# Optimization experiments

Hardware: AMD Instinct MI355X
Metric: run time of the kernel (lower is better)

## Reference

```python
import math
import jax, jax.numpy as jnp
from jax import lax

D_MODEL = 1024
BATCH = 32
SEQ = 256
DEPTH = 4
DEC_BATCH = 2
DEC_SEQ = 2048
PAST_LEN = 512

GRID_W = 64
N_BRANCH = 4
BRANCH_W = D_MODEL // 2
SSM_GROUP = 16
SSM_GROUPS = BRANCH_W // SSM_GROUP
SSM_STATE = 64
FFT_GROUPS = 4
FFT_GW = BRANCH_W // FFT_GROUPS
MLA_HEADS = 8
NOPE_DIM = 64
ROPE_DIM = 32
V_DIM = BRANCH_W // MLA_HEADS
QK_DIM = NOPE_DIM + ROPE_DIM
Q_RANK = 3 * D_MODEL // 8
KV_RANK = D_MODEL // 4
ROPE_THETA = 10000.0
CONV_W = 3
D_FF = -(-8 * D_MODEL // (3 * 256)) * 256
Q_BLOCK = 128
EPS = 1e-6

OFF_SSM = 0
OFF_FFT = OFF_SSM + BRANCH_W
OFF_CQ = OFF_FFT + BRANCH_W
OFF_CKV = OFF_CQ + Q_RANK
OFF_KPE = OFF_CKV + KV_RANK
OFF_CONV = OFF_KPE + ROPE_DIM
IN_COLS = OFF_CONV + 3 * BRANCH_W


def rms_norm(x, g):
    xf = x.astype(jnp.float32)
    y = xf * lax.rsqrt(jnp.mean(xf * xf, axis=-1, keepdims=True) + EPS)
    return (y * g.astype(jnp.float32)).astype(x.dtype)


def modulation(cond, w_ada, b_ada):
    m = jax.nn.silu(cond) @ w_ada + b_ada
    return jnp.split(m[:, None, :], 6, axis=-1)


def axial_rope(n_tok):
    rows = n_tok // GRID_W
    row = jnp.repeat(jnp.arange(rows, dtype=jnp.float32), GRID_W)
    col = jnp.tile(jnp.arange(GRID_W, dtype=jnp.float32), rows)
    n_freq = ROPE_DIM // 4
    inv = ROPE_THETA ** (-jnp.arange(n_freq, dtype=jnp.float32) / n_freq)
    ang = jnp.concatenate([row[:, None] * inv, col[:, None] * inv], axis=-1)
    return jnp.cos(ang), jnp.sin(ang)


def apply_rope(x, cos, sin):
    xf = x.astype(jnp.float32).reshape(x.shape[:-1] + (ROPE_DIM // 2, 2))
    xe, xo = xf[..., 0], xf[..., 1]
    c, s = cos[:, None, :], sin[:, None, :]
    out = jnp.stack([xe * c - xo * s, xe * s + xo * c], axis=-1)
    return out.reshape(x.shape).astype(x.dtype)


def attention(q, k, v):
    b, lq, h, dk = q.shape
    nb = lq // Q_BLOCK
    qb = q.reshape(b, nb, Q_BLOCK, h, dk).transpose(1, 0, 2, 3, 4)
    scale = dk ** -0.5

    def one_block(qblk):
        s = jnp.einsum('bqhd,bkhd->bhqk', qblk, k).astype(jnp.float32) * scale
        p = jax.nn.softmax(s, axis=-1).astype(v.dtype)
        return jnp.einsum('bhqk,bkhd->bqhd', p, v)

    o = lax.map(one_block, qb)
    return o.transpose(1, 0, 2, 3, 4).reshape(b, lq, h, v.shape[-1])


def mla_queries(c_q, q_a_norm_g, w_uq, q_norm_g, rope_cs):
    b, l, _ = c_q.shape
    q = (rms_norm(c_q, q_a_norm_g) @ w_uq).reshape(b, l, MLA_HEADS, QK_DIM)
    q = rms_norm(q, q_norm_g)
    if rope_cs is not None:
        q = jnp.concatenate([q[..., :NOPE_DIM], apply_rope(q[..., NOPE_DIM:], *rope_cs)], axis=-1)
    return q


def mla_keys_values(ckv_n, k_pe, w_ukv, k_norm_g, rope_cs):
    b, l, _ = ckv_n.shape
    kv = (ckv_n @ w_ukv).reshape(b, l, MLA_HEADS, NOPE_DIM + V_DIM)
    k_nope, v = kv[..., :NOPE_DIM], kv[..., NOPE_DIM:]
    k_rot = jnp.broadcast_to(k_pe[:, :, None, :], (b, l, MLA_HEADS, ROPE_DIM)).astype(k_nope.dtype)
    k = rms_norm(jnp.concatenate([k_nope, k_rot], axis=-1), k_norm_g)
    if rope_cs is not None:
        k = jnp.concatenate([k[..., :NOPE_DIM], apply_rope(k[..., NOPE_DIM:], *rope_cs)], axis=-1)
    return k, v


def _cplx_affine_combine(e1, e2):
    a1r, a1i, b1r, b1i = e1
    a2r, a2i, b2r, b2i = e2
    return (a2r * a1r - a2i * a1i,
            a2r * a1i + a2i * a1r,
            a2r * b1r - a2i * b1i + b2r,
            a2r * b1i + a2i * b1r + b2i)


def ssm_scan(uf, h0, lam_re, lam_im, log_dt, b_re, b_im, c_re, c_im, reverse):
    f32 = jnp.float32
    lam_re, lam_im = lam_re.astype(f32), lam_im.astype(f32)
    dt = jnp.exp(log_dt.astype(f32))[:, None]
    mag = jnp.exp(lam_re * dt)
    a_re, a_im = mag * jnp.cos(lam_im * dt), mag * jnp.sin(lam_im * dt)
    den = lam_re * lam_re + lam_im * lam_im
    f_re = ((a_re - 1.0) * lam_re + a_im * lam_im) / den
    f_im = (a_im * lam_re - (a_re - 1.0) * lam_im) / den
    b_re, b_im = b_re.astype(f32), b_im.astype(f32)
    bb_re = f_re[..., None] * b_re - f_im[..., None] * b_im
    bb_im = f_re[..., None] * b_im + f_im[..., None] * b_re
    x_re = jnp.einsum('blgc,gpc->blgp', uf, bb_re)
    x_im = jnp.einsum('blgc,gpc->blgp', uf, bb_im)
    a_re_t = jnp.broadcast_to(a_re, x_re.shape)
    a_im_t = jnp.broadcast_to(a_im, x_re.shape)
    acc_re, acc_im, h_re, h_im = lax.associative_scan(
        _cplx_affine_combine, (a_re_t, a_im_t, x_re, x_im), axis=1, reverse=reverse)
    if h0 is not None:
        s_re, s_im = h0[..., 0][:, None], h0[..., 1][:, None]
        h_re, h_im = (h_re + acc_re * s_re - acc_im * s_im,
                      h_im + acc_re * s_im + acc_im * s_re)
    y = (jnp.einsum('blgp,gcp->blgc', h_re, c_re.astype(f32))
         - jnp.einsum('blgp,gcp->blgc', h_im, c_im.astype(f32)))
    end = 0 if reverse else -1
    final = jnp.stack([h_re[:, end], h_im[:, end]], axis=-1)
    return y, final


def s5_branch(u, h0, lam_re, lam_im, log_dt, b_re, b_im, c_re, c_im, d_skip, w_glu):
    b, l, _ = u.shape
    uf = u.astype(jnp.float32).reshape(b, l, SSM_GROUPS, SSM_GROUP)
    ys, finals = [], []
    for d, rev in ((0, False), (1, True)):
        init = None if h0 is None else h0[:, d].astype(jnp.float32)
        y_d, h_d = ssm_scan(uf, init, lam_re[d], lam_im[d], log_dt[d], b_re[d], b_im[d],
                            c_re[d], c_im[d], rev)
        ys.append(y_d)
        finals.append(h_d)
    y = ys[0] + ys[1] + uf * d_skip.astype(jnp.float32).reshape(SSM_GROUPS, SSM_GROUP)
    y = jax.nn.gelu(y.reshape(b, l, BRANCH_W)).astype(u.dtype)
    y = y * jax.nn.sigmoid(y @ w_glu)
    return y, jnp.stack(finals, axis=1).astype(u.dtype)


def fourier_branch(u):
    b, l, _ = u.shape
    ug = u.astype(jnp.float32).reshape(b, l, FFT_GROUPS, FFT_GW)
    f = jnp.fft.fft2(ug, axes=(1, 3), norm='ortho')
    return jnp.real(f).reshape(b, l, BRANCH_W).astype(u.dtype)


def short_conv(z, conv_w):
    rhs = conv_w[:, None, :].astype(z.dtype)
    return lax.conv_general_dilated(z, rhs, window_strides=(1,), padding=((1, 1),),
                                    dimension_numbers=('NWC', 'WIO', 'NWC'),
                                    feature_group_count=z.shape[-1])


def mixer(xn, lp, ctx, rope_cs):
    b, l, _ = xn.shape
    z = xn @ lp['w_in']
    u_ssm = z[..., OFF_SSM:OFF_SSM + BRANCH_W]
    u_fft = z[..., OFF_FFT:OFF_FFT + BRANCH_W]
    c_q = z[..., OFF_CQ:OFF_CQ + Q_RANK]
    c_kv = z[..., OFF_CKV:OFF_CKV + KV_RANK]
    k_pe = z[..., OFF_KPE:OFF_KPE + ROPE_DIM]
    h_in = z[..., OFF_CONV:OFF_CONV + BRANCH_W]
    g_b = z[..., OFF_CONV + BRANCH_W:OFF_CONV + 2 * BRANCH_W]
    g_c = z[..., OFF_CONV + 2 * BRANCH_W:OFF_CONV + 3 * BRANCH_W]

    ckv_n = rms_norm(c_kv, lp['kv_a_norm_g'])
    q = mla_queries(c_q, lp['q_a_norm_g'], lp['w_uq'], lp['q_norm_g'], rope_cs)
    k, v = mla_keys_values(ckv_n, k_pe, lp['w_ukv'], lp['k_norm_g'], rope_cs)
    if ctx is None:
        h0 = None
    else:
        ckv_ctx, kpe_ctx, h0 = ctx
        k_c, v_c = mla_keys_values(ckv_ctx, kpe_ctx, lp['w_ukv'], lp['k_norm_g'], None)
        k = jnp.concatenate([k, k_c.astype(k.dtype)], axis=1)
        v = jnp.concatenate([v, v_c.astype(v.dtype)], axis=1)
    y_attn = attention(q, k, v).reshape(b, l, MLA_HEADS * V_DIM)

    y_ssm, ssm_final = s5_branch(u_ssm, h0, lp['ssm_lam_re'], lp['ssm_lam_im'], lp['ssm_log_dt'],
                                 lp['ssm_b_re'], lp['ssm_b_im'], lp['ssm_c_re'], lp['ssm_c_im'],
                                 lp['ssm_d'], lp['w_glu'])
    y_fft = fourier_branch(u_fft)
    y_conv = g_b * short_conv(g_c * h_in, lp['conv_w'])

    branches = jnp.stack([y_ssm, y_fft, y_attn.astype(y_ssm.dtype), y_conv], axis=2)
    proj = jnp.einsum('blkw,kwd->blkd', branches, lp['w_branch'])
    gates = jax.nn.sigmoid(xn @ lp['w_gate'] + lp['b_gate']).reshape(b, l, N_BRANCH, D_MODEL)
    out = jnp.sum(gates * proj, axis=2) @ lp['w_out']
    return out, ckv_n, k_pe, ssm_final


def swiglu(xn, w_ffn_in, w_ffn_out):
    gu = xn @ w_ffn_in
    g, u = gu[..., :D_FF], gu[..., D_FF:]
    return (jax.nn.silu(g) * u) @ w_ffn_out


def layer(x, cond, lp, ctx, rope_cs):
    sh_m, sc_m, g_m, sh_f, sc_f, g_f = modulation(cond, lp['w_ada'], lp['b_ada'])
    xn = rms_norm(x, lp['norm_mix_g']) * (1 + sc_m) + sh_m
    mix, ckv_n, k_pe, ssm_final = mixer(xn, lp, ctx, rope_cs)
    x = x + g_m * mix
    xn = rms_norm(x, lp['norm_ffn_g']) * (1 + sc_f) + sh_f
    x = x + g_f * swiglu(xn, lp['w_ffn_in'], lp['w_ffn_out'])
    return x, ckv_n, k_pe, ssm_final


def setup_inputs(seed: int = 0) -> dict:
    key = jax.random.key(seed)
    ks = iter(jax.random.split(key, 48))
    f32 = jnp.float32

    def nrm(shape, scale):
        return jax.random.normal(next(ks), shape, f32) * scale

    n_idx = jnp.arange(SSM_STATE, dtype=f32)
    sdir = (DEPTH, 2, SSM_GROUPS)
    return {
        'x_prompt': nrm((BATCH, SEQ, D_MODEL), 1.0),
        'x_sample': nrm((DEC_BATCH, DEC_SEQ, D_MODEL), 1.0),
        'cache_ckv': nrm((DEC_BATCH, DEPTH, PAST_LEN, KV_RANK), 1.0),
        'cache_kpe': nrm((DEC_BATCH, DEPTH, PAST_LEN, ROPE_DIM), 1.0),
        'state_ssm': nrm((DEC_BATCH, DEPTH, 2, SSM_GROUPS, SSM_STATE, 2), 0.1),
        'c': nrm((DEC_BATCH, D_MODEL), 1.0),
        'c_ctx': nrm((D_MODEL,), 1.0),
        'norm_mix_g': 1.0 + nrm((DEPTH, D_MODEL), 0.02),
        'norm_ffn_g': 1.0 + nrm((DEPTH, D_MODEL), 0.02),
        'w_ada': nrm((DEPTH, D_MODEL, 6 * D_MODEL), 0.5 * D_MODEL ** -0.5),
# ... rest of the reference not shown
```

## Files before the change

kernel.hip:

```cpp
#include <hip/hip_runtime.h>
#include <hip/hip_cooperative_groups.h>
#include <cstdio>
#include <cstdint>
namespace cg = cooperative_groups;

#define DI __device__ __forceinline__
#define LAS __attribute__((address_space(3)))
typedef unsigned short bf16_t;
typedef short bf16x8 __attribute__((ext_vector_type(8)));
typedef float f32x4 __attribute__((ext_vector_type(4)));
typedef float f32x2 __attribute__((ext_vector_type(2)));
typedef float f32x16 __attribute__((ext_vector_type(16)));
typedef unsigned u32x4 __attribute__((ext_vector_type(4)));
typedef unsigned u32x2 __attribute__((ext_vector_type(2)));
typedef __bf16 bf16x2_t __attribute__((ext_vector_type(2)));

#ifndef N_LAUNCH_MODE
#define N_LAUNCH_MODE 0
#endif

constexpr int DM = 1024, NCTX = 8192, NLAT = 4096, MTOK = 12288, MKV = 13312, NLAYER = 4;
constexpr int ZLD = 3328, NG1 = 7424, DFF = 2816;
constexpr int OFF_FFT = 512, OFF_CQ = 1024, OFF_CKV = 1408, OFF_KPE = 1664, OFF_HIN = 1696, OFF_GB = 2208, OFF_GC = 2720;
constexpr float EPS = 1e-6f;
constexpr int NTHREADS = 512, NWAVES = 8;
constexpr int LDS_BYTES = 131072 + 16;

constexpr size_t al256(size_t x) { return (x + 255) & ~(size_t)255; }
constexpr size_t WT_G1 = 0;
constexpr size_t WT_UQ = WT_G1 + (size_t)NG1 * 1024 * 2;
constexpr size_t WT_UKN = WT_UQ + (size_t)768 * 384 * 2;
constexpr size_t WT_UV = WT_UKN + (size_t)512 * 256 * 2;
constexpr size_t WT_GLU = WT_UV + (size_t)512 * 256 * 2;
constexpr size_t WT_BR = WT_GLU + (size_t)512 * 512 * 2;
constexpr size_t WT_OUT = WT_BR + (size_t)4 * 1024 * 512 * 2;
constexpr size_t WT_FIN = WT_OUT + (size_t)1024 * 1024 * 2;
constexpr size_t WT_FOUT = WT_FIN + (size_t)5632 * 1024 * 2;
constexpr size_t WS_Z = al256(WT_FOUT + (size_t)1024 * 2816 * 2);
constexpr size_t WS_GATES = WS_Z + (size_t)MTOK * ZLD * 2;
constexpr size_t WS_XN = WS_GATES + (size_t)MTOK * 4096 * 2;
constexpr size_t WS_CQN = WS_XN + (size_t)MTOK * 1024 * 2;
constexpr size_t WS_CKVN = WS_CQN + (size_t)MTOK * 384 * 2;
constexpr size_t WS_QRAW = WS_CKVN + (size_t)MKV * 256 * 2;
constexpr size_t WS_KNOPE = WS_QRAW + (size_t)MTOK * 768 * 2;
constexpr size_t WS_VT = WS_KNOPE + (size_t)MKV * 512 * 2;
constexpr size_t WS_K = WS_VT + (size_t)512 * MKV * 2;
constexpr size_t WS_PQT = WS_K + (size_t)MKV * 768 * 2;
constexpr size_t PQT_LAT_EL = (size_t)512 * 16384;
constexpr size_t WS_BR = WS_PQT + (size_t)512 * 24576 * 2;
constexpr size_t WS_YPRE = WS_CQN;
constexpr size_t WS_X = WS_BR + (size_t)4 * MTOK * 512 * 2;
constexpr size_t WS_DCH = WS_X + (size_t)MTOK * 1024 * 4;
constexpr size_t WS_DCTX = WS_DCH + (size_t)1024 * 512 * 2;
constexpr size_t WS_DLAT = WS_DCTX + (size_t)256 * 512 * 2;
constexpr size_t WS_MOD = WS_DLAT + (size_t)2048 * 4096 * 2;
constexpr size_t WS_ROPE = al256(WS_MOD + (size_t)4 * 3 * 6144 * 4);
constexpr size_t WS_SSMA = WS_ROPE + (size_t)2048 * 32 * 4;
constexpr size_t WS_BBC = WS_SSMA + (size_t)256 * 64 * 4 * 4;
constexpr size_t WS_CCAT = WS_BBC + (size_t)256 * 128 * 16 * 2;
constexpr size_t WS_CST = WS_CCAT + (size_t)256 * 16 * 128 * 2;
constexpr size_t WS_BAR = WS_CST + (size_t)2 * 2 * 32 * 8 * 128 * 4;
constexpr size_t WS_FT = WS_BAR + 16384;
constexpr size_t WS_END = WS_FT + (size_t)NLAT * 512 * 2;

constexpr size_t OUT_CKV = (size_t)MTOK * 1024, OUT_KPE = OUT_CKV + (size_t)32 * 4 * 256 * 256, OUT_SSM = OUT_KPE + (size_t)32 * 4 * 256 * 32;

DI unsigned pk2(float a, float b) { f32x2 v = {a, b}; bf16x2_t r = __builtin_convertvector(v, bf16x2_t); return __builtin_bit_cast(unsigned, r); }
DI float bflo(unsigned u) { return __uint_as_float(u << 16); }
DI float bfhi(unsigned u) { return __uint_as_float(u & 0xffff0000u); }
DI float sigmoidf_(float x) { return __builtin_amdgcn_rcpf(1.f + __builtin_amdgcn_exp2f(-1.44269504f * x)); }
DI float siluf_(float x) { return x * sigmoidf_(x); }
DI float geluf_(float x) { const float y = 0.7978845608f * (x + 0.044715f * x * x * x); return x * sigmoidf_(2.f * y); }
DI float wave_sum(float v) {
#pragma unroll
    for (int o = 1; o < 64; o <<= 1) v += __shfl_xor(v, o);
    return v;
}
DI void keep(const bf16x8& v) { asm volatile("" :: "v"(v)); }
DI void opaque16(f32x16& v) { asm volatile("" : "+v"(v)); }
DI void opaque4(f32x4& v) { asm volatile("" : "+v"(v)); }
DI float xmax32(float v) { const unsigned uu = __float_as_uint(v); const u32x2 r = __builtin_amdgcn_permlane32_swap(uu, uu, false, false); return fmaxf(__uint_as_float(r[0]), __uint_as_float(r[1])); }
DI int cond_of(int r) { return r < NCTX ? 0 : 1 + ((r - NCTX) >> 11); }

namespace pg8 {
constexpr int BM = 256, BK = 64, HALF = 128, HTB = HALF * BK * 2, STAGE_BYTES = 8 * HTB, NXCD = 8, WGM = 8;
DI int lds_byte(int r, int c) { const int st = (r >> 4) * 2 + (c >> 5), rr = r & 15, cc = c & 31, ob = rr * 64 + cc * 2; return st * 1024 + (ob ^ (((ob >> 9) & 1) << 5)); }
DI void stage_rc(int b, int& R, int& C) { const int st = b / 1024, sb = b % 1024, swz = sb ^ (((sb >> 9) & 1) << 5); R = (st >> 1) * 16 + swz / 64; C = (st & 1) * 32 + (swz % 64) / 2; }
DI int perm32(int rho) { const int n = rho >> 4, i = rho & 15; return 8 * (i >> 2) + 4 * n + (i & 3); }

struct Unit { int pm, pn, z; };
struct Sched {
    const char* A; const char* B; size_t azs, bzs;
    int lda, ldb, K, nM, nN, nZ, kind, G, c;
    DI bool next(int i, Unit& u) const {
        const int nwg = nM * nN;
        if (kind == 2) {
            const long L = (long)(i / nZ) * G + c; if (L >= nwg) return false;
            u.z = i % nZ; u.pm = (int)L / nN; u.pn = (int)L % nN; return true;
        }
        const long L = (long)i * G + c;
        if (kind == 1) { if (L >= (long)nwg * nZ) return false; u.z = (int)(L / nwg); const int r = (int)(L % nwg); u.pm = r / nN; u.pn = r % nN; return true; }
        if (L >= nwg) return false;
        int wgid = (int)L; { const int q = nwg / NXCD, r = nwg % NXCD, xcd = wgid % NXCD, off = wgid / NXCD; wgid = (xcd < r ? xcd * (q + 1) : r * (q + 1) + (xcd - r) * q) + off; }
        const int nig = WGM * nN, gid = wgid / nig, fm = gid * WGM, gsz = (nM - fm) < WGM ? (nM - fm) : WGM;
        u.pm = fm + ((wgid % nig) % gsz); u.pn = (wgid % nig) / gsz; u.z = 0; return true;
    }
    DI const char* aptr(const Unit& u) const { return A + (size_t)u.z * azs + (size_t)u.pm * (size_t)(BM * 2) * lda; }
    DI const char* bptr(const Unit& u) const { return B + (size_t)u.z * bzs + (size_t)u.pn * (size_t)(BM * 2) * ldb; }
};

template <class Epi>
DI void gemm_phase(LAS unsigned char* lds, const Sched& S, const Epi& E) {
    int tid = threadIdx.x; asm volatile("" : "+v"(tid));
    const int wid = __builtin_amdgcn_readfirstlane(tid >> 6), lane = tid & 63, wr = wid >> 2, wc = wid & 3, fr = lane & 15, fq = lane >> 4;
    const int K = S.K, nt = K / BK;
    unsigned voffA[2], voffB[2];
#pragma unroll
    for (int i = 0; i < 2; ++i) { int R, C; stage_rc(tid * 16 + i * 8192, R, C); const int Rb = E.perm ? ((R & ~31) + perm32(R & 31)) : R;
        voffA[i] = (unsigned)(R * S.lda + C) * 2u; voffB[i] = (unsigned)(Rb * S.ldb + C) * 2u; }
    const size_t kstep = (size_t)(BK * 2);
    const size_t hstepA = (size_t)HALF * S.lda * 2, hstepB = (size_t)HALF * S.ldb * 2;
    const unsigned ldsw = (unsigned)wid * 1024u;
    const int aoff = lds_byte(wr * 64 + fr, fq * 8), boff = lds_byte(wc * 32 + fr, fq * 8);
#define PG8_SA(b, h) (((b) * 2 + (h)) * HTB)
#define PG8_SB(b, h) ((4 + (b) * 2 + (h)) * HTB)
#define PG8_STAGE(bufoff, gbase, voff) do { _Pragma("unroll") for (int _i = 0; _i < 2; ++_i) \
        __builtin_amdgcn_global_load_lds((const unsigned*)((const char*)(gbase) + (voff)[_i]), (LAS unsigned*)(lds + (bufoff) + ldsw + _i * 8192), 16, 0, 0); } while (0)
#define PG8_LDA(dst, b, h) do { _Pragma("unroll") for (int m = 0; m < 4; ++m) _Pragma("unroll") for (int k = 0; k < 2; ++k) dst[m][k] = *(const LAS bf16x8*)(lds + PG8_SA(b, h) + aoff + m * 2048 + k * 1024); } while (0)
#define PG8_LDB(dst, b, h) do { _Pragma("unroll") for (int n = 0; n < 2; ++n) _Pragma("unroll") for (int k = 0; k < 2; ++k) dst[n][k] = *(const LAS bf16x8*)(lds + PG8_SB(b, h) + boff + n * 2048 + k * 1024); } while (0)
#define PG8_MMA(ai, bj, At, Bt) do { __builtin_amdgcn_s_setprio(1); _Pragma("unroll") for (int m = 0; m < 4; ++m) _Pragma("unroll") for (int n = 0; n < 2; ++n) _Pragma("unroll") for (int k = 0; k < 2; ++k) \
        acc[ai][bj][m][n] = __builtin_amdgcn_mfma_f32_16x16x32_bf16(Bt[n][k], At[m][k], acc[ai][bj][m][n], 0, 0, 0); __builtin_amdgcn_s_setprio(0); } while (0)
#define PG8_WAIT_V(n) asm volatile("s_waitcnt vmcnt(" #n ")" ::: "memory")
#define PG8_WAIT_L(n) asm volatile("s_waitcnt lgkmcnt(" #n ")" ::: "memory")
#define PG8_BAR __builtin_amdgcn_s_barrier()
#define PG8_SCHED __builtin_amdgcn_sched_barrier(0)
    Unit cur, nxt; int ui = 0;
    if (!S.next(0, cur)) return;
    f32x4 acc[2][2][4][2];
#pragma unroll
    for (int a = 0; a < 2; ++a)
#pragma unroll
        for (int b = 0; b < 2; ++b)
#pragma unroll
            for (int m = 0; m < 4; ++m)
#pragma unroll
                for (int n = 0; n < 2; ++n) acc[a][b][m][n] = (f32x4){0.f, 0.f, 0.f, 0.f};
    bf16x8 At[4][2], B0[2][2], B1[2][2];
    const char* cA = S.aptr(cur); const char* cB = S.bptr(cur);
    PG8_STAGE(PG8_SB(0, 0), cB, voffB); PG8_STAGE(PG8_SA(0, 0), cA, voffA); PG8_STAGE(PG8_SB(0, 1), cB + hstepB, voffB); PG8_STAGE(PG8_SA(0, 1), cA + hstepA, voffA);
    if (wr == 1) PG8_BAR;
    PG8_WAIT_V(4); PG8_BAR;
    PG8_STAGE(PG8_SB(1, 0), cB + kstep, voffB); PG8_STAGE(PG8_SA(1, 0), cA + kstep, voffA); PG8_STAGE(PG8_SB(1, 1), cB + hstepB + kstep, voffB);
    PG8_WAIT_V(6); PG8_BAR;
    for (;;) {
        const bool has_next = S.next(ui + 1, nxt);
        const char* nA = has_next ? S.aptr(nxt) : cA; const char* nB = has_next ? S.bptr(nxt) : cB;
        for (int t = 0; t < nt; t += 2) {
            const bool last = (t == nt - 2);
            const char* a1 = cA + (size_t)(t + 1) * kstep;
            const char* a2 = last ? nA : cA + (size_t)(t + 2) * kstep; const char* b2 = last ? nB : cB + (size_t)(t + 2) * kstep;
            const char* a3 = a2 + kstep; const char* b3 = b2 + kstep;
            PG8_LDB(B0, 0, 0); PG8_SCHED; PG8_LDA(At, 0, 0); PG8_STAGE(PG8_SA(1, 1), a1 + hstepA, voffA);
            PG8_WAIT_L(8); PG8_BAR; PG8_WAIT_L(0); PG8_MMA(0, 0, At, B0); PG8_BAR; PG8_SCHED;
            PG8_LDB(B1, 0, 1); PG8_STAGE(PG8_SB(0, 0), b2, voffB);
// ... 398 lines not shown
        keep(U); keep(BB[0]); keep(BB[1]); keep(BB[2]); keep(BB[3]);
        asm volatile("s_nop 15\n\ts_nop 15\n\ts_nop 15\n\ts_nop 15" : "+v"(X[0]), "+v"(X[1]), "+v"(X[2]), "+v"(X[3]));
#pragma unroll
        for (int half = 0; half < 2; ++half) {
#pragma unroll
            for (int nb = 0; nb < 4; ++nb)
#pragma unroll
                for (int q = 0; q < 8; ++q) { const int mrow = (q & 3) + 8 * (q >> 2) + 4 * hh;
                    Xl[mrow * 128 + nb * 32 + l31] = X[nb][8 * half + q]; }
#pragma unroll 16
            for (int st = 0; st < 16; ++st) {
                const float xr = Xl[st * 128 + lane], xi = Xl[st * 128 + 64 + lane];
                const float nr = ar * hr - ai * hi + xr, ni = ar * hi + ai * hr + xi; hr = nr; hi = ni;
                if (WRITE_Y) *(LAS unsigned*)(Hl + st * 136 + 2 * lane) = pk2(hr, hi);
            }
            if (WRITE_Y) {
                f32x4 y = {0.f, 0.f, 0.f, 0.f}; opaque4(y);
#pragma unroll
                for (int kk = 0; kk < 4; ++kk) { const bf16x8 hb = *(const LAS bf16x8*)(Hl + (lane & 15) * 136 + 32 * kk + 8 * (lane >> 4));
                    y = __builtin_amdgcn_mfma_f32_16x16x32_bf16(CC[kk], hb, y, 0, 0, 0); keep(hb); keep(CC[kk]); }
                const int s2 = 32 * i + 16 * half + (lane & 15), tok2 = d == 0 ? tok0 + s2 : tok0 + 255 - s2;
                u32x2 o; o.x = pk2(y[0], y[1]); o.y = pk2(y[2], y[3]);
                *(u32x2*)(ydir + (size_t)tok2 * 512 + g * 16 + 4 * (lane >> 4)) = o;
            }
        }
    }
    if (!lat) *(f32x2*)(C.out + OUT_SSM + (((((size_t)sb * 4 + layer) * 2 + d) * 32 + g) * 64 + lane) * 2) = (f32x2){hr, hi};
    else if (!WRITE_Y) *(f32x2*)(WSP(float, WS_CST) + (((((size_t)(sb - 32) * 2 + d) * 32 + g) * 8 + jc) * 64 + lane) * 2) = (f32x2){hr, hi};
}
DI void ssm_phase_a(const Ctx& C, int layer) {
    LAS unsigned char* wl = C.lds + C.wave * 12800;
    for (int j = C.gw; j < 2048 + 896; j += C.NGW) {
        if (j < 2048) { const int sb = j >> 6, d = (j >> 5) & 1, g = j & 31; ssm_job<true>(C, layer, sb, d, g, 0, wl); }
        else { const int q = j - 2048, jc = q % 7, r = q / 7, sb = 32 + (r >> 6), d = (r >> 5) & 1, g = r & 31; ssm_job<false>(C, layer, sb, d, g, jc, wl); }
    }
}
DI void ssm_phase_b(const Ctx& C, int layer, int gw, int ngw) {
    LAS unsigned char* wl = C.lds + C.wave * 12800;
    for (int j = gw; j < 1024; j += ngw) { const int jc = j & 7, r = j >> 3, sb = 32 + (r >> 6), d = (r >> 5) & 1, g = r & 31; ssm_job<true>(C, layer, sb, d, g, jc, wl); }
}
DI void ssm_finish(const Ctx& C, int layer) {
    const bf16_t* y0 = WSP(bf16_t, WS_XN); const bf16_t* y1 = y0 + (size_t)MTOK * 512; const float* dsk = C.in[25] + layer * 512 + 8 * C.lane;
    const f32x4 d0 = *(const f32x4*)dsk, d1 = *(const f32x4*)(dsk + 4);
    for (int r = C.gw; r < MTOK; r += C.NGW) {
        const u32x4 a = *(const u32x4*)(y0 + (size_t)r * 512 + 8 * C.lane), b = *(const u32x4*)(y1 + (size_t)r * 512 + 8 * C.lane), u = *(const u32x4*)(WSP(bf16_t, WS_Z) + (size_t)r * ZLD + 8 * C.lane);
        u32x4 o;
        o.x = pk2(geluf_(bflo(a.x) + bflo(b.x) + bflo(u.x) * d0[0]), geluf_(bfhi(a.x) + bfhi(b.x) + bfhi(u.x) * d0[1]));
        o.y = pk2(geluf_(bflo(a.y) + bflo(b.y) + bflo(u.y) * d0[2]), geluf_(bfhi(a.y) + bfhi(b.y) + bfhi(u.y) * d0[3]));
        o.z = pk2(geluf_(bflo(a.z) + bflo(b.z) + bflo(u.z) * d1[0]), geluf_(bfhi(a.z) + bfhi(b.z) + bfhi(u.z) * d1[1]));
        o.w = pk2(geluf_(bflo(a.w) + bflo(b.w) + bflo(u.w) * d1[2]), geluf_(bfhi(a.w) + bfhi(b.w) + bfhi(u.w) * d1[3]));
        *(u32x4*)(WSP(bf16_t, WS_YPRE) + (size_t)r * 512 + 8 * C.lane) = o;
    }
}

DI void k_post(const Ctx& C, int layer) {
    const float* kg = C.in[17] + layer * 96; const int h = C.lane >> 3, sub = C.lane & 7;
    for (int r = C.gw; r < MKV; r += C.NGW) {
        const u32x4 kn = *(const u32x4*)(WSP(bf16_t, WS_KNOPE) + (size_t)r * 512 + h * 64 + 8 * sub);
        float e[4];
        if (r < MTOK) { const u32x2 kp = *(const u32x2*)(WSP(bf16_t, WS_Z) + (size_t)r * ZLD + OFF_KPE + 4 * sub); e[0] = bflo(kp.x); e[1] = bfhi(kp.x); e[2] = bflo(kp.y); e[3] = bfhi(kp.y); }
        else { const int rr = r - MTOK, b = rr >> 9, pos = rr & 511; const f32x4 kp = *(const f32x4*)(C.in[3] + (((size_t)b * 4 + layer) * 512 + pos) * 32 + 4 * sub); e[0] = kp[0]; e[1] = kp[1]; e[2] = kp[2]; e[3] = kp[3]; }
        const bool own = r >= NCTX && r < MTOK;
        f32x4 cs = {1.f, 0.f, 1.f, 0.f};
        if (own) cs = *(const f32x4*)(WSP(float, WS_ROPE) + ((size_t)((r - NCTX) & 2047) * 16 + 2 * sub) * 2);
        float v[8] = {bflo(kn.x), bfhi(kn.x), bflo(kn.y), bfhi(kn.y), bflo(kn.z), bfhi(kn.z), bflo(kn.w), bfhi(kn.w)};
        float ss = e[0] * e[0] + e[1] * e[1] + e[2] * e[2] + e[3] * e[3];
#pragma unroll
        for (int j = 0; j < 8; ++j) ss += v[j] * v[j];
        ss += __shfl_xor(ss, 1); ss += __shfl_xor(ss, 2); ss += __shfl_xor(ss, 4);
        const float rinv = __builtin_amdgcn_rsqf(ss * (1.f / 96.f) + EPS);
#pragma unroll
        for (int j = 0; j < 8; ++j) v[j] *= rinv * kg[8 * sub + j];
#pragma unroll
        for (int j = 0; j < 4; ++j) e[j] *= rinv * kg[64 + 4 * sub + j];
        if (own) {
            const float a0 = e[0] * cs[0] - e[1] * cs[1], b0 = e[0] * cs[1] + e[1] * cs[0], a1 = e[2] * cs[2] - e[3] * cs[3], b1 = e[2] * cs[3] + e[3] * cs[2];
            e[0] = a0; e[1] = b0; e[2] = a1; e[3] = b1; }
        bf16_t* kr = WSP(bf16_t, WS_K) + (size_t)r * 768 + h * 96;
        *(u32x4*)(kr + 8 * sub) = (u32x4){pk2(v[0], v[1]), pk2(v[2], v[3]), pk2(v[4], v[5]), pk2(v[6], v[7])};
        *(u32x2*)(kr + 64 + 4 * sub) = (u32x2){pk2(e[0], e[1]), pk2(e[2], e[3])};
    }
}

struct KVF { bf16x8 k[6]; bf16x8 v[2][2]; };
DI int attn_row0(bool lat, int b, int t) { return lat ? (t < 64 ? NCTX + b * 2048 + 32 * t : MTOK + b * 512 + 32 * (t - 64)) : b * 256 + 32 * t; }
DI void attn_load(const bf16_t* Kb, const bf16_t* Vb, int kr0, int l31, int hh, KVF& f) {
    const bf16_t* kp = Kb + (size_t)(kr0 + l31) * 768;
#pragma unroll
    for (int kk = 0; kk < 6; ++kk) f.k[kk] = *(const bf16x8*)(kp + 16 * kk);
#pragma unroll
    for (int db = 0; db < 2; ++db)
#pragma unroll
        for (int s = 0; s < 2; ++s) { const bf16_t* vp = Vb + (size_t)db * 32 * MKV + kr0 + 16 * s + 4 * hh;
            const u32x2 lo = *(const u32x2*)vp, hi2 = *(const u32x2*)(vp + 8); u32x4 w = {lo.x, lo.y, hi2.x, hi2.y}; f.v[db][s] = __builtin_bit_cast(bf16x8, w); }
}
DI void attn_tile(const KVF& f, const bf16x8 (&Q)[6], f32x16& O0, f32x16& O1, float& mrun, float& lrun) {
    f32x16 S;
#pragma unroll
    for (int q = 0; q < 16; ++q) S[q] = 0.f;
    opaque16(S);
#pragma unroll
    for (int kk = 0; kk < 6; ++kk) S = __builtin_amdgcn_mfma_f32_32x32x16_bf16(f.k[kk], Q[kk], S, 0, 0, 0);
    float mt = S[0];
#pragma unroll
    for (int q = 1; q < 16; ++q) mt = fmaxf(mt, S[q]);
    mt = xmax32(mt);
    const float mnew = fmaxf(mrun, mt), alpha = __builtin_amdgcn_exp2f(mrun - mnew); mrun = mnew;
    float ls = 0.f;
#pragma unroll
    for (int q = 0; q < 16; ++q) { S[q] = __builtin_amdgcn_exp2f(S[q] - mnew); ls += S[q]; }
    lrun = lrun * alpha + ls;
#pragma unroll
    for (int q = 0; q < 16; ++q) { O0[q] *= alpha; O1[q] *= alpha; }
#pragma unroll
    for (int s = 0; s < 2; ++s) { u32x4 p = {pk2(S[8 * s], S[8 * s + 1]), pk2(S[8 * s + 2], S[8 * s + 3]), pk2(S[8 * s + 4], S[8 * s + 5]), pk2(S[8 * s + 6], S[8 * s + 7])};
        const bf16x8 pf = __builtin_bit_cast(bf16x8, p);
        O0 = __builtin_amdgcn_mfma_f32_32x32x16_bf16(f.v[0][s], pf, O0, 0, 0, 0);
        O1 = __builtin_amdgcn_mfma_f32_32x32x16_bf16(f.v[1][s], pf, O1, 0, 0, 0); }
}
DI void attn_q(const Ctx& C, int layer, bool lat, int q0, int qt, int h, bf16x8 (&Q)[6]) {
    const int lane = C.lane, hh = lane >> 5, l31 = lane & 31;
    const float* qg = C.in[16] + layer * 96;
    const bf16_t* qr = WSP(bf16_t, WS_QRAW) + (size_t)(q0 + l31) * 768 + h * 96 + 8 * hh;
    float v[6][8]; float ss = 0.f;
#pragma unroll
    for (int kk = 0; kk < 6; ++kk) { const u32x4 w = *(const u32x4*)(qr + 16 * kk);
        v[kk][0] = bflo(w.x); v[kk][1] = bfhi(w.x); v[kk][2] = bflo(w.y); v[kk][3] = bfhi(w.y); v[kk][4] = bflo(w.z); v[kk][5] = bfhi(w.z); v[kk][6] = bflo(w.w); v[kk][7] = bfhi(w.w);
#pragma unroll
        for (int j = 0; j < 8; ++j) ss += v[kk][j] * v[kk][j]; }
    ss += __shfl_xor(ss, 32);
    const float rinv = __builtin_amdgcn_rsqf(ss * (1.f / 96.f) + EPS) * (0.10206207261596575f * 1.4426950408889634f);
#pragma unroll
    for (int kk = 0; kk < 6; ++kk)
#pragma unroll
        for (int j = 0; j < 8; ++j) v[kk][j] *= rinv * qg[16 * kk + 8 * hh + j];
    if (lat) { const int pos = qt * 32 + l31;
#pragma unroll
        for (int kk = 4; kk < 6; ++kk) { const float* cs = WSP(float, WS_ROPE) + ((size_t)pos * 16 + 8 * (kk - 4) + 4 * hh) * 2;
#pragma unroll
            for (int pr = 0; pr < 4; ++pr) { const float c = cs[2 * pr], s = cs[2 * pr + 1], xe = v[kk][2 * pr], xo = v[kk][2 * pr + 1]; v[kk][2 * pr] = xe * c - xo * s; v[kk][2 * pr + 1] = xe * s + xo * c; } } }
#pragma unroll
    for (int kk = 0; kk < 6; ++kk) { u32x4 p = {pk2(v[kk][0], v[kk][1]), pk2(v[kk][2], v[kk][3]), pk2(v[kk][4], v[kk][5]), pk2(v[kk][6], v[kk][7])}; Q[kk] = __builtin_bit_cast(bf16x8, p); }
}
constexpr int ATT_KB = 32 * 208, ATT_BUF = ATT_KB + 64 * 80, ATT_GRP = 2 * ATT_BUF, ATT_PART_OFF = 49152;
DI void attn_stage_load(const Ctx& C, bool lat, int b, int h, int t, int tg, u32x4 (&r)[3]) {
    const int kr0 = attn_row0(lat, b, t);
    { const int row = tg / 12, col = tg % 12; r[0] = *(const u32x4*)(WSP(bf16_t, WS_K) + (size_t)(kr0 + row) * 768 + h * 96 + col * 8); }
    if (tg < 128) { const int c = tg + 256, row = c / 12, col = c % 12; r[1] = *(const u32x4*)(WSP(bf16_t, WS_K) + (size_t)(kr0 + row) * 768 + h * 96 + col * 8); }
    { const int row = tg >> 2, col = tg & 3; r[2] = *(const u32x4*)(WSP(bf16_t, WS_VT) + (size_t)(h * 64 + row) * MKV + kr0 + col * 8); }
}
DI void attn_stage_store(LAS unsigned char* buf, int tg, const u32x4 (&r)[3]) {
    { const int row = tg / 12, col = tg % 12; *(LAS u32x4*)(buf + row * 208 + col * 16) = r[0]; }
    if (tg < 128) { const int c = tg + 256, row = c / 12, col = c % 12; *(LAS u32x4*)(buf + row * 208 + col * 16) = r[1]; }
    { const int row = tg >> 2, col = tg & 3; *(LAS u32x4*)(buf + ATT_KB + row * 80 + col * 16) = r[2]; }
}
DI void attn_frags(const LAS unsigned char* buf, int l31, int hh, KVF& f) {
#pragma unroll
    for (int kk = 0; kk < 6; ++kk) f.k[kk] = *(const LAS bf16x8*)(buf + l31 * 208 + 32 * kk + 16 * hh);
#pragma unroll
    for (int db = 0; db < 2; ++db)
#pragma unroll
        for (int s = 0; s < 2; ++s) { const LAS unsigned char* vp = buf + ATT_KB + (32 * db + l31) * 80 + 32 * s + 8 * hh;
            const u32x2 lo = *(const LAS u32x2*)vp, hi2 = *(const LAS u32x2*)(vp + 16); u32x4 w = {lo.x, lo.y, hi2.x, hi2.y}; f.v[db][s] = __builtin_bit_cast(bf16x8, w); }
}
DI void attn_run(const Ctx& C, bool lat, int b, int h, int t0, int nt, const bf16x8 (&Q)[6], f32x16& O0, f32x16& O1, float& mrun, float& lrun) {
    const int lane = C.lane, hh = lane >> 5, l31 = lane & 31, tg = C.tid & 255;
    LAS unsigned char* gbuf = C.lds + (C.wave >> 2) * ATT_GRP;
    u32x4 r[3];
    attn_stage_load(C, lat, b, h, t0, tg, r); attn_stage_store(gbuf, tg, r);
    __syncthreads();
    for (int i = 0; i < nt; ++i) {
        if (i + 1 < nt) attn_stage_load(C, lat, b, h, t0 + i + 1, tg, r);
        KVF f; attn_frags(gbuf + (i & 1) * ATT_BUF, l31, hh, f);
        attn_tile(f, Q, O0, O1, mrun, lrun);
        if (i + 1 < nt) attn_stage_store(gbuf + ((i + 1) & 1) * ATT_BUF, tg, r);
        __syncthreads();
    }
}
DI void attn_store(const Ctx& C, int q0, int h, const f32x16& O0, const f32x16& O1, float lsum) {
    const int lane = C.lane, hh = lane >> 5, l31 = lane & 31;
    const float il = 1.f / lsum;
    bf16_t* op = WSP(bf16_t, WS_BR) + ((size_t)2 * MTOK + q0 + l31) * 512 + h * 64 + 4 * hh;
#pragma unroll
    for (int qd = 0; qd < 4; ++qd) {
        *(u32x2*)(op + 8 * qd) = (u32x2){pk2(O0[4 * qd] * il, O0[4 * qd + 1] * il), pk2(O0[4 * qd + 2] * il, O0[4 * qd + 3] * il)};
        *(u32x2*)(op + 32 + 8 * qd) = (u32x2){pk2(O1[4 * qd] * il, O1[4 * qd + 1] * il), pk2(O1[4 * qd + 2] * il, O1[4 * qd + 3] * il)};
    }
}
DI void attn_phase(const Ctx& C, int layer) {
// ... 2 lines not shown
    for (int it4 = C.bid; it4 < 256; it4 += C.G) {
        const int item = it4 * 4 + (C.wave & 3), qt = item & 63, h = (item >> 6) & 7, b = item >> 9, q0 = NCTX + b * 2048 + qt * 32;
        bf16x8 Q[6]; attn_q(C, layer, true, q0, qt, h, Q);
        f32x16 O0, O1;
#pragma unroll
        for (int q = 0; q < 16; ++q) { O0[q] = 0.f; O1[q] = 0.f; }
        float mrun = -1e30f, lrun = 0.f;
        attn_run(C, true, b, h, half * 40, 40, Q, O0, O1, mrun, lrun);
        if (half == 1) {
#pragma unroll
            for (int q = 0; q < 16; ++q) { part[q * 64 + C.lane] = O0[q]; part[(16 + q) * 64 + C.lane] = O1[q]; }
            part[32 * 64 + C.lane] = mrun; part[33 * 64 + C.lane] = lrun;
        }
        __syncthreads();
        if (half == 0) {
            const float m1 = part[32 * 64 + C.lane], l1 = part[33 * 64 + C.lane];
            const float m = fmaxf(mrun, m1), a0 = __builtin_amdgcn_exp2f(mrun - m), a1 = __builtin_amdgcn_exp2f(m1 - m);
#pragma unroll
            for (int q = 0; q < 16; ++q) { O0[q] = O0[q] * a0 + part[q * 64 + C.lane] * a1; O1[q] = O1[q] * a0 + part[(16 + q) * 64 + C.lane] * a1; }
            float lsum = lrun * a0 + l1 * a1; lsum += __shfl_xor(lsum, 32);
            attn_store(C, q0, h, O0, O1, lsum);
        }
        __syncthreads();
    }
    for (int it = C.bid; it < 256; it += C.G) {
        const int h = it & 7, b = it >> 3, qt = C.wave, q0 = b * 256 + qt * 32;
        bf16x8 Q[6]; attn_q(C, layer, false, q0, qt, h, Q);
        f32x16 O0, O1;
#pragma unroll
        for (int q = 0; q < 16; ++q) { O0[q] = 0.f; O1[q] = 0.f; }
        float mrun = -1e30f, lrun = 0.f;
        attn_run(C, false, b, h, 0, 8, Q, O0, O1, mrun, lrun);
        float lsum = lrun + __shfl_xor(lrun, 32);
        attn_store(C, q0, h, O0, O1, lsum);
    }
}

constexpr int PH_PER_LAYER = 11, N_PHASES = 1 + NLAYER * PH_PER_LAYER;

DI void set_sched(pg8::Sched& S, const void* A, const void* B, int lda, int ldb, int K, int nM, int nN, int nZ, int kind, size_t azs, size_t bzs) {
    S.A = (const char*)A; S.B = (const char*)B; S.azs = azs; S.bzs = bzs; S.lda = lda; S.ldb = ldb; S.K = K; S.nM = nM; S.nN = nN; S.nZ = nZ; S.kind = kind;
}
DI void set_epi(Epi& E, int mode, int perm, void* O, int ldc, size_t zstride, void* O2, const void* X0, const void* X1) {
    E.mode = mode; E.perm = perm; E.O = O; E.ldc = ldc; E.zstride = zstride; E.O2 = O2; E.X0 = X0; E.X1 = X1;
}
#define RUN_GEMM(SCHED_ARGS, EPI_ARGS) do { pg8::Sched S; S.G = C.G; S.c = C.bid; set_sched SCHED_ARGS; Epi E; set_epi EPI_ARGS; pg8::gemm_phase<Epi>(C.lds, S, E); } while (0)
#define RUN_GEMM_ON(GX, CX, SCHED_ARGS, EPI_ARGS) do { pg8::Sched S; S.G = (GX); S.c = (CX); set_sched SCHED_ARGS; Epi E; set_epi EPI_ARGS; pg8::gemm_phase<Epi>(C.lds, S, E); } while (0)
DI void run_phase(const Ctx& C, int ph) {
    if (ph == 0) { phase0(C); __syncthreads(); convert_weights(C, 0, 0, CW_ALL, C.gw, C.NGW); return; }
    const int layer = (ph - 1) / PH_PER_LAYER, sub = (ph - 1) % PH_PER_LAYER;
    const float* mod = WSP(float, WS_MOD) + (size_t)layer * 3 * 6144;
    switch (sub) {
    case 0:
        if (layer > 0) convert_weights(C, layer, C.G > 192 ? CW_FIN_END : 0, CW_ALL, C.gw, C.NGW);
        norm_rows(C, layer, layer == 0, 0); break;
    case 1:
        RUN_GEMM((S, WSP(bf16_t, WS_XN), WSP(bf16_t, WT_G1), 1024, 1024, 1024, 48, 29, 1, 0, 0, 0),
                 (E, M_G1, 1, WSP(bf16_t, WS_Z), 0, 0, WSP(bf16_t, WS_GATES), C.in[30] + layer * 4096, nullptr)); break;
    case 2:
        RUN_GEMM((S, WSP(bf16_t, WS_DCH), WSP(bf16_t, WS_Z) + OFF_FFT, 512, ZLD, 512, 4, 48, 1, 0, 0, 0), (E, M_FFT1, 1, WSP(bf16_t, WS_PQT), 0, 0, nullptr, nullptr, nullptr));
        pc_rows(C, layer); ssm_phase_a(C, layer); break;
    case 3: {
        const int NB = 64, GF = C.G - NB, cf = C.bid - NB;
        if (C.bid < NB || GF <= 0) {
            const int sh = (GF > 0 && C.bid >= 32) ? 1 : 0;
            for (int pass = 0; pass < (GF > 0 ? 1 : 2); ++pass) {
                const int s2 = GF > 0 ? sh : pass;
                RUN_GEMM_ON(GF > 0 ? 32 : C.G, GF > 0 ? C.bid - 32 * sh : C.bid,
                            (S, WSP(bf16_t, WS_DLAT) + s2 * 2048, WSP(bf16_t, WS_PQT) + PQT_LAT_EL + s2 * 2048, 4096, 8192, 2048, 8, 2, 2, 1, 0, (size_t)4096 * 2),
                            (E, M_BF16, 1, s2 ? WSP(bf16_t, WS_FT) : WSP(bf16_t, WS_BR) + ((size_t)1 * MTOK + NCTX) * 512, 512, (size_t)2048 * 512, nullptr, nullptr, nullptr));
            }
        }
        if (C.bid >= NB || GF <= 0) {
            const int gq = GF > 0 ? GF : C.G, c0 = GF > 0 ? cf : C.bid;
            RUN_GEMM_ON(gq, c0, (S, WSP(bf16_t, WS_CQN), WSP(bf16_t, WT_UQ), 384, 384, 384, 48, 3, 1, 0, 0, 0), (E, M_BF16, 1, WSP(bf16_t, WS_QRAW), 768, 0, nullptr, nullptr, nullptr));
            RUN_GEMM_ON(gq, (c0 + gq - 144 % gq) % gq, (S, WSP(bf16_t, WS_CKVN), WSP(bf16_t, WT_UKN), 256, 256, 256, 52, 2, 1, 0, 0, 0), (E, M_BF16, 1, WSP(bf16_t, WS_KNOPE), 512, 0, nullptr, nullptr, nullptr));
            RUN_GEMM_ON(gq, (c0 + 2 * gq - (144 + 104) % gq) % gq, (S, WSP(bf16_t, WT_UV), WSP(bf16_t, WS_CKVN), 256, 256, 256, 2, 52, 1, 0, 0, 0), (E, M_BF16, 1, WSP(bf16_t, WS_VT), MKV, 0, nullptr, nullptr, nullptr));
            RUN_GEMM_ON(gq, (c0 + 2 * gq - (144 + 208) % gq) % gq, (S, WSP(bf16_t, WS_DCTX), WSP(bf16_t, WS_PQT), 512, 16384, 512, 1, 2, 32, 1, 0, (size_t)512 * 2),
                        (E, M_BF16, 1, WSP(bf16_t, WS_BR) + (size_t)1 * MTOK * 512, 512, (size_t)256 * 512, nullptr, nullptr, nullptr));
            ssm_phase_b(C, layer, c0 * NWAVES + C.wave, gq * NWAVES);
        }
        break; }
    case 4:
        k_post(C, layer); ssm_finish(C, layer);
        for (int r = C.gw; r < NLAT; r += C.NGW) {
            bf16_t* dst = WSP(bf16_t, WS_BR) + ((size_t)1 * MTOK + NCTX + r) * 512 + 8 * C.lane;
            const u32x4 a = *(const u32x4*)dst, b = *(const u32x4*)(WSP(bf16_t, WS_FT) + (size_t)r * 512 + 8 * C.lane);
            u32x4 o; o.x = pk2(bflo(a.x) + bflo(b.x), bfhi(a.x) + bfhi(b.x)); o.y = pk2(bflo(a.y) + bflo(b.y), bfhi(a.y) + bfhi(b.y));
            o.z = pk2(bflo(a.z) + bflo(b.z), bfhi(a.z) + bfhi(b.z)); o.w = pk2(bflo(a.w) + bflo(b.w), bfhi(a.w) + bfhi(b.w));
            *(u32x4*)dst = o;
        }
        break;
    case 5:
        attn_phase(C, layer);
        __syncthreads();
        RUN_GEMM((S, WSP(bf16_t, WS_YPRE), WSP(bf16_t, WT_GLU), 512, 512, 512, 48, 2, 1, 0, 0, 0), (E, M_GLU, 1, WSP(bf16_t, WS_BR), 0, 0, nullptr, WSP(bf16_t, WS_YPRE), nullptr)); break;
    case 6:
        RUN_GEMM((S, WSP(bf16_t, WS_BR), WSP(bf16_t, WT_BR), 512, 512, 512, 48, 4, 4, 2, (size_t)MTOK * 512 * 2, (size_t)1024 * 512 * 2),
                 (E, M_BRANCH, 1, WSP(bf16_t, WS_Z), 0, 0, WSP(bf16_t, WS_XN), WSP(bf16_t, WS_GATES), nullptr));
        if (C.G > 192 && C.bid >= 192 && layer + 1 < NLAYER) convert_weights(C, layer + 1, 0, CW_GLU_END, (C.bid - 192) * NWAVES + C.wave, (C.G - 192) * NWAVES);
        break;
    case 7:
        RUN_GEMM((S, WSP(bf16_t, WS_XN), WSP(bf16_t, WT_OUT), 1024, 1024, 1024, 48, 4, 1, 0, 0, 0),
                 (E, M_RES, 0, WSP(float, WS_X), 0, 0, (void*)(mod + 2048), layer == 0 ? C.in[0] : WSP(float, WS_X), layer == 0 ? C.in[1] : WSP(float, WS_X) + (size_t)NCTX * 1024));
        if (C.G > 192 && C.bid >= 192 && layer + 1 < NLAYER) convert_weights(C, layer + 1, CW_GLU_END, CW_BR_END, (C.bid - 192) * NWAVES + C.wave, (C.G - 192) * NWAVES);
        break;
    case 8:
        norm_rows(C, layer, false, 1); break;
    case 9:
        RUN_GEMM((S, WSP(bf16_t, WS_XN), WSP(bf16_t, WT_FIN), 1024, 1024, 1024, 48, 22, 1, 0, 0, 0), (E, M_SWIGLU, 1, WSP(bf16_t, WS_Z), 0, 0, nullptr, nullptr, nullptr)); break;
    case 10:
        RUN_GEMM((S, WSP(bf16_t, WS_Z), WSP(bf16_t, WT_FOUT), DFF, DFF, DFF, 48, 4, 1, 0, 0, 0),
                 (E, M_RES, 0, layer == NLAYER - 1 ? C.out : WSP(float, WS_X), 0, 0, (void*)(mod + 5120), WSP(float, WS_X), WSP(float, WS_X) + (size_t)NCTX * 1024));
        if (C.G > 192 && C.bid >= 192 && layer + 1 < NLAYER) convert_weights(C, layer + 1, CW_BR_END, CW_FIN_END, (C.bid - 192) * NWAVES + C.wave, (C.G - 192) * NWAVES);
        break;
    }
}

#define XB_TMO      128
#define XB_XCNT(j)  (256  + 64 * (j))
#define XB_XSUB(j)  (1280 + 64 * (j))
#define XB_XGEN(j)  (2304 + 64 * (j))
#define XB_TOP      3328
#define XB_TOPGEN   3392
#define XCD_BAR_WORDS 3456
#define XB_SPIN_CAP (1u << 18)

__device__ __forceinline__ unsigned xb_ld(unsigned* p)              { return __hip_atomic_load(p, __ATOMIC_RELAXED, __HIP_MEMORY_SCOPE_AGENT); }
__device__ __forceinline__ unsigned xb_add(unsigned* p, unsigned v) { return __hip_atomic_fetch_add(p, v, __ATOMIC_RELAXED, __HIP_MEMORY_SCOPE_AGENT); }
__device__ __forceinline__ unsigned xb_xcc_id() { return (unsigned)__builtin_amdgcn_s_getreg((3 << 11) | 20) & 0xFu; }
#define XB_SPIN(cond, bar) do { unsigned _sp = 0; while (cond) { __builtin_amdgcn_s_sleep(1); \
    if ((++_sp & 255u) == 0u) { if (xb_ld(&(bar)[XB_TMO])) break; if (_sp > XB_SPIN_CAP) { atomicAdd(&(bar)[XB_TMO], 1u); break; } } } } while (0)

struct XcdBarrier {
    unsigned* bar; unsigned x;
    volatile LAS unsigned* st;
};

__device__ __forceinline__ XcdBarrier xcd_barrier_post(unsigned* bar, volatile LAS unsigned* st) {
    XcdBarrier b; b.bar = bar; b.x = xb_xcc_id(); b.st = st;
    if (threadIdx.x == 0) (void)xb_add(&bar[XB_XCNT(b.x)], 1u);
    return b;
}
__device__ __forceinline__ void xcd_barrier_complete(unsigned* bar, unsigned x, unsigned& nloc, unsigned& nx) {
    const unsigned G = gridDim.x * gridDim.y * gridDim.z;
    unsigned sum, cnt, mine, sp = 0u;
    for (;;) {
        sum = 0u; cnt = 0u; mine = 0u;
#pragma unroll
        for (unsigned j = 0; j < 16; ++j) { const unsigned c = xb_ld(&bar[XB_XCNT(j)]); sum += c; cnt += (c > 0u) ? 1u : 0u; mine = (j == x) ? c : mine; }
        if (sum == G) break;
        __builtin_amdgcn_s_sleep(1);
        if ((++sp & 255u) == 0u) { if (xb_ld(&bar[XB_TMO])) break; if (sp > XB_SPIN_CAP) { atomicAdd(&bar[XB_TMO], 1u); break; } }
    }
    nloc = mine > 0u ? mine : 1u; nx = cnt > 0u ? cnt : 1u;
}

__device__ __forceinline__ void xcd_barrier(const XcdBarrier& b) {
    asm volatile("s_waitcnt vmcnt(0)" ::: "memory");
    __syncthreads();
    if (threadIdx.x == 0) {
        unsigned* bar = b.bar;
        __builtin_amdgcn_s_waitcnt(0);
        unsigned nloc = b.st[0], nx = b.st[1];
        if (nloc == 0u) { xcd_barrier_complete(bar, b.x, nloc, nx); b.st[0] = nloc; b.st[1] = nx; }
        const unsigned old = xb_add(&bar[XB_XSUB(b.x)], 1u);
        const unsigned gen = old / nloc;
        if (old + 1u == (gen + 1u) * nloc) {
            __builtin_amdgcn_fence(__ATOMIC_RELEASE, "agent");
            asm volatile("s_waitcnt vmcnt(0)" ::: "memory");
            const unsigned og = xb_add(&bar[XB_TOP], 1u);
            const unsigned tg = og / nx;
            if (og + 1u == (tg + 1u) * nx) xb_add(&bar[XB_TOPGEN], 1u);
            else XB_SPIN(xb_ld(&bar[XB_TOPGEN]) == tg, bar);
            __builtin_amdgcn_fence(__ATOMIC_ACQUIRE, "agent");
// ... 56 lines not shown
```

Measured before the change: 3.732 ms.

## Fuse key post-processing, SSM finish and FFT-branch add into one row pass

Replaces the separate k_post, ssm_finish and FFT-add loops in phase 4 with a single per-row pass. Each row's key normalisation and rotary, the SSM output combine with D-skip and GELU, and the FFT residual add now happen in one iteration over all KV rows. This cuts repeated passes over the workspace and loop overhead. Separately, the attention max reduction now uses a shfl_xor across 32 lanes instead of permlane32_swap, which may be slower per tile.

```diff
diff --git a/kernel.hip b/kernel.hip
--- a/kernel.hip
+++ b/kernel.hip
@@ -79,7 +79,6 @@
 DI void keep(const bf16x8& v) { asm volatile("" :: "v"(v)); }
 DI void opaque16(f32x16& v) { asm volatile("" : "+v"(v)); }
 DI void opaque4(f32x4& v) { asm volatile("" : "+v"(v)); }
-DI float xmax32(float v) { const unsigned uu = __float_as_uint(v); const u32x2 r = __builtin_amdgcn_permlane32_swap(uu, uu, false, false); return fmaxf(__uint_as_float(r[0]), __uint_as_float(r[1])); }
 DI int cond_of(int r) { return r < NCTX ? 0 : 1 + ((r - NCTX) >> 11); }
 
 namespace pg8 {
@@ -644,6 +643,54 @@
     }
 }
 
+DI void pe_rows(const Ctx& C, int layer) {
+    const bf16_t* y0 = WSP(bf16_t, WS_XN); const bf16_t* y1 = y0 + (size_t)MTOK * 512; const float* dsk = C.in[25] + layer * 512 + 8 * C.lane;
+    const f32x4 d0 = *(const f32x4*)dsk, d1 = *(const f32x4*)(dsk + 4);
+    const float* kg = C.in[17] + layer * 96; const int h = C.lane >> 3, sub = C.lane & 7;
+    for (int r = C.gw; r < MKV; r += C.NGW) {
+        const u32x4 kn = *(const u32x4*)(WSP(bf16_t, WS_KNOPE) + (size_t)r * 512 + h * 64 + 8 * sub);
+        float e[4];
+        if (r < MTOK) { const u32x2 kp = *(const u32x2*)(WSP(bf16_t, WS_Z) + (size_t)r * ZLD + OFF_KPE + 4 * sub); e[0] = bflo(kp.x); e[1] = bfhi(kp.x); e[2] = bflo(kp.y); e[3] = bfhi(kp.y); }
+        else { const int rr = r - MTOK, b = rr >> 9, pos = rr & 511; const f32x4 kp = *(const f32x4*)(C.in[3] + (((size_t)b * 4 + layer) * 512 + pos) * 32 + 4 * sub); e[0] = kp[0]; e[1] = kp[1]; e[2] = kp[2]; e[3] = kp[3]; }
+        const bool own = r >= NCTX && r < MTOK;
+        f32x4 cs = {1.f, 0.f, 1.f, 0.f};
+        if (own) cs = *(const f32x4*)(WSP(float, WS_ROPE) + ((size_t)((r - NCTX) & 2047) * 16 + 2 * sub) * 2);
+        u32x4 ya = {0u, 0u, 0u, 0u}, yb = ya, yu = ya, fa = ya, fb = ya;
+        if (r < MTOK) { ya = *(const u32x4*)(y0 + (size_t)r * 512 + 8 * C.lane); yb = *(const u32x4*)(y1 + (size_t)r * 512 + 8 * C.lane); yu = *(const u32x4*)(WSP(bf16_t, WS_Z) + (size_t)r * ZLD + 8 * C.lane); }
+        if (own) { fa = *(const u32x4*)(WSP(bf16_t, WS_BR) + ((size_t)1 * MTOK + r) * 512 + 8 * C.lane); fb = *(const u32x4*)(WSP(bf16_t, WS_FT) + (size_t)(r - NCTX) * 512 + 8 * C.lane); }
+        float v[8] = {bflo(kn.x), bfhi(kn.x), bflo(kn.y), bfhi(kn.y), bflo(kn.z), bfhi(kn.z), bflo(kn.w), bfhi(kn.w)};
+        float ss = e[0] * e[0] + e[1] * e[1] + e[2] * e[2] + e[3] * e[3];
+#pragma unroll
+        for (int j = 0; j < 8; ++j) ss += v[j] * v[j];
+        ss += __shfl_xor(ss, 1); ss += __shfl_xor(ss, 2); ss += __shfl_xor(ss, 4);
+        const float rinv = __builtin_amdgcn_rsqf(ss * (1.f / 96.f) + EPS);
+#pragma unroll
+        for (int j = 0; j < 8; ++j) v[j] *= rinv * kg[8 * sub + j];
+#pragma unroll
+        for (int j = 0; j < 4; ++j) e[j] *= rinv * kg[64 + 4 * sub + j];
+        if (own) {
+            const float a0 = e[0] * cs[0] - e[1] * cs[1], b0 = e[0] * cs[1] + e[1] * cs[0], a1 = e[2] * cs[2] - e[3] * cs[3], b1 = e[2] * cs[3] + e[3] * cs[2];
+            e[0] = a0; e[1] = b0; e[2] = a1; e[3] = b1; }
+        bf16_t* kr = WSP(bf16_t, WS_K) + (size_t)r * 768 + h * 96;
+        *(u32x4*)(kr + 8 * sub) = (u32x4){pk2(v[0], v[1]), pk2(v[2], v[3]), pk2(v[4], v[5]), pk2(v[6], v[7])};
+        *(u32x2*)(kr + 64 + 4 * sub) = (u32x2){pk2(e[0], e[1]), pk2(e[2], e[3])};
+        if (r < MTOK) {
+            u32x4 o;
+            o.x = pk2(geluf_(bflo(ya.x) + bflo(yb.x) + bflo(yu.x) * d0[0]), geluf_(bfhi(ya.x) + bfhi(yb.x) + bfhi(yu.x) * d0[1]));
+            o.y = pk2(geluf_(bflo(ya.y) + bflo(yb.y) + bflo(yu.y) * d0[2]), geluf_(bfhi(ya.y) + bfhi(yb.y) + bfhi(yu.y) * d0[3]));
+            o.z = pk2(geluf_(bflo(ya.z) + bflo(yb.z) + bflo(yu.z) * d1[0]), geluf_(bfhi(ya.z) + bfhi(yb.z) + bfhi(yu.z) * d1[1]));
+            o.w = pk2(geluf_(bflo(ya.w) + bflo(yb.w) + bflo(yu.w) * d1[2]), geluf_(bfhi(ya.w) + bfhi(yb.w) + bfhi(yu.w) * d1[3]));
+            *(u32x4*)(WSP(bf16_t, WS_YPRE) + (size_t)r * 512 + 8 * C.lane) = o;
+        }
+        if (own) {
+            u32x4 o; o.x = pk2(bflo(fa.x) + bflo(fb.x), bfhi(fa.x) + bfhi(fb.x)); o.y = pk2(bflo(fa.y) + bflo(fb.y), bfhi(fa.y) + bfhi(fb.y));
+            o.z = pk2(bflo(fa.z) + bflo(fb.z), bfhi(fa.z) + bfhi(fb.z)); o.w = pk2(bflo(fa.w) + bflo(fb.w), bfhi(fa.w) + bfhi(fb.w));
+            *(u32x4*)(WSP(bf16_t, WS_BR) + ((size_t)1 * MTOK + r) * 512 + 8 * C.lane) = o;
+        }
+    }
+}
+
+
 struct KVF { bf16x8 k[6]; bf16x8 v[2][2]; };
 DI int attn_row0(bool lat, int b, int t) { return lat ? (t < 64 ? NCTX + b * 2048 + 32 * t : MTOK + b * 512 + 32 * (t - 64)) : b * 256 + 32 * t; }
 DI void attn_load(const bf16_t* Kb, const bf16_t* Vb, int kr0, int l31, int hh, KVF& f) {
@@ -666,7 +713,7 @@
     float mt = S[0];
 #pragma unroll
     for (int q = 1; q < 16; ++q) mt = fmaxf(mt, S[q]);
-    mt = xmax32(mt);
+    mt = fmaxf(mt, __shfl_xor(mt, 32));
     const float mnew = fmaxf(mrun, mt), alpha = __builtin_amdgcn_exp2f(mrun - mnew); mrun = mnew;
     float ls = 0.f;
 #pragma unroll
@@ -835,15 +882,7 @@
         }
         break; }
     case 4:
-        k_post(C, layer); ssm_finish(C, layer);
-        for (int r = C.gw; r < NLAT; r += C.NGW) {
-            bf16_t* dst = WSP(bf16_t, WS_BR) + ((size_t)1 * MTOK + NCTX + r) * 512 + 8 * C.lane;
-            const u32x4 a = *(const u32x4*)dst, b = *(const u32x4*)(WSP(bf16_t, WS_FT) + (size_t)r * 512 + 8 * C.lane);
-            u32x4 o; o.x = pk2(bflo(a.x) + bflo(b.x), bfhi(a.x) + bfhi(b.x)); o.y = pk2(bflo(a.y) + bflo(b.y), bfhi(a.y) + bfhi(b.y));
-            o.z = pk2(bflo(a.z) + bflo(b.z), bfhi(a.z) + bfhi(b.z)); o.w = pk2(bflo(a.w) + bflo(b.w), bfhi(a.w) + bfhi(b.w));
-            *(u32x4*)dst = o;
-        }
-        break;
+        pe_rows(C, layer); break;
     case 5:
         attn_phase(C, layer);
         __syncthreads();
```

Result: no change. 3.696 ms (-1.0%).
